# Optimization experiments

Measured on AMD Instinct MI355X. Metric: run time of the kernel, lower is better.

Reference implementation:

```python
"""Hybrid streaming-encoder block (Hymba-style parallel head groups, Conformer macaron FFNs, adaLN conditioning).

Inputs:
  x : (BATCH, SEQ, D_MODEL) float32 residual stream
  c : (BATCH, D_MODEL) float32 per-sequence conditioning vector
  plus all learned parameters (stacked over DEPTH).
Output:
  (BATCH, SEQ, D_MODEL) float32

Per layer:
  mod = silu(c) W_ada + b_ada -> (shift, scale, gate) for 3 sub-layers
  x += 1/2 * (1+g0) * SwiGLU_1(mod0(RMSNorm(x)))
  h = mod1(RMSNorm(x)); P = h W_in = [q|k|v|x_c|B|C]
     group A: chunked attention (own chunk + 8 previous chunks), QK-norm, clipped relative-position bias
     group B: B * causal_dwconv3(C * x_c)
  x += (1+g1) * W_out [RMSNorm(A) | RMSNorm(B)]
  x += 1/2 * (1+g2) * SwiGLU_2(mod2(RMSNorm(x)))
  x = RMSNorm(x)   (Conformer block-final norm)
"""
import jax, jax.numpy as jnp
from jax import lax

D_MODEL = 1024
BATCH = 8
SEQ = 8192
DEPTH = 1

CHUNK = 64
LEFT_CHUNKS = 8
BAND = (LEFT_CHUNKS + 1) * CHUNK
D_MIX = D_MODEL
D_ATTN = D_MIX // 2
D_CONV = D_MIX - D_ATTN
HEAD_DIM = 64
N_HEADS = D_ATTN // HEAD_DIM
CONV_WIDTH = 3
MAX_REL = 128
N_REL = 2 * MAX_REL + 1
D_FF = 2816
N_SUB = 3
FFN_RES = 0.5
EPS = 1e-6
NEG_INF = -1e30


def rms_norm(x, g):
    xf = x.astype(jnp.float32)
    y = xf * lax.rsqrt(jnp.mean(xf * xf, axis=-1, keepdims=True) + EPS)
    return (y * g.astype(jnp.float32)).astype(x.dtype)


def adaln_pre(x, g, shift, scale):
    return rms_norm(x, g) * (1.0 + scale[:, None, :]) + shift[:, None, :]


def swiglu(h, w_gu, w_down):
    gu = h @ w_gu
    g, u = jnp.split(gu, 2, axis=-1)
    return (jax.nn.silu(g) * u) @ w_down


def chunked_rel_attention(q, k, v, rel_bias):
    """q, k, v: (B, S, H, Dh); each query chunk attends to its own chunk and the 8 previous chunks."""
    B, S, H, Dh = q.shape
    nc = S // CHUNK
    pad = LEFT_CHUNKS * CHUNK
    k_pad = jnp.pad(k, ((0, 0), (pad, 0), (0, 0), (0, 0)))
    v_pad = jnp.pad(v, ((0, 0), (pad, 0), (0, 0), (0, 0)))
    q_chunks = q.reshape(B, nc, CHUNK, H, Dh).transpose(1, 0, 2, 3, 4)
    a = jnp.arange(CHUNK)[:, None]
    j = jnp.arange(BAND)[None, :]
    rel_idx = jnp.clip(j - pad - a, -MAX_REL, MAX_REL) + MAX_REL
    bias = rel_bias[:, rel_idx].astype(jnp.float32)
    sm_scale = HEAD_DIM ** -0.5

    def one_chunk(args):
        i, qc = args
        start = i * CHUNK
        kb = lax.dynamic_slice_in_dim(k_pad, start, BAND, axis=1)
        vb = lax.dynamic_slice_in_dim(v_pad, start, BAND, axis=1)
        s = jnp.einsum('bqhd,bkhd->bhqk', qc, kb,
                       preferred_element_type=jnp.float32) * sm_scale + bias
        key_pos = start - pad + jnp.arange(BAND)
        s = jnp.where((key_pos >= 0)[None, None, None, :], s, NEG_INF)
        p = jax.nn.softmax(s, axis=-1)
        return jnp.einsum('bhqk,bkhd->bqhd', p.astype(vb.dtype), vb)

    out = lax.map(one_chunk, (jnp.arange(nc), q_chunks))
    return out.transpose(1, 0, 2, 3, 4).reshape(B, S, H, Dh)


def causal_depthwise_conv(u, w_conv, b_conv):
    """u: (B, S, C); w_conv: (CONV_WIDTH, C); left-padded depthwise conv over positions."""
    ch = u.shape[-1]
    y = lax.conv_general_dilated(
        u, w_conv[:, None, :].astype(u.dtype), window_strides=(1,),
        padding=[(CONV_WIDTH - 1, 0)], dimension_numbers=('NWC', 'WIO', 'NWC'),
        feature_group_count=ch)
    return y + b_conv


def hybrid_mixer(h, w_in, q_norm_g, k_norm_g, rel_bias, w_conv, b_conv,
                 g_attn_out, g_conv_out, w_out):
    B, S, _ = h.shape
    proj = h @ w_in
    q, k, v, xc, gate_b, gate_c = jnp.split(
        proj, [D_ATTN, 2 * D_ATTN, 3 * D_ATTN, 3 * D_ATTN + D_CONV,
               3 * D_ATTN + 2 * D_CONV], axis=-1)
    q = rms_norm(q.reshape(B, S, N_HEADS, HEAD_DIM), q_norm_g)
    k = rms_norm(k.reshape(B, S, N_HEADS, HEAD_DIM), k_norm_g)
    v = v.reshape(B, S, N_HEADS, HEAD_DIM)
    y_attn = chunked_rel_attention(q, k, v, rel_bias).reshape(B, S, D_ATTN)
    y_conv = gate_b * causal_depthwise_conv(gate_c * xc, w_conv, b_conv)
    y = jnp.concatenate([rms_norm(y_attn, g_attn_out), rms_norm(y_conv, g_conv_out)], axis=-1)
    return y @ w_out


def setup_inputs(seed: int = 0) -> dict:
    key = jax.random.key(seed)
    ks = jax.random.split(key, 24)
    f32 = jnp.float32
    D, L = D_MODEL, DEPTH
    nrm = lambda k, shape, s: jax.random.normal(k, shape, f32) * s
    return {
        "x": nrm(ks[0], (BATCH, SEQ, D), 1.0),
        "c": nrm(ks[1], (BATCH, D), 1.0),
        "w_ada": nrm(ks[2], (L, D, N_SUB * 3 * D), 0.1 * D ** -0.5),
        "b_ada": nrm(ks[3], (L, N_SUB * 3 * D), 0.01),
        "g_norm": 1.0 + nrm(ks[4], (L, N_SUB, D), 0.02),
        "w_ffn1_in": nrm(ks[5], (L, D, 2 * D_FF), D ** -0.5),
        "w_ffn1_out": nrm(ks[6], (L, D_FF, D), D_FF ** -0.5),
        "w_in": nrm(ks[7], (L, D, 3 * D_ATTN + 3 * D_CONV), D ** -0.5),
        "q_norm_g": 1.0 + nrm(ks[8], (L, HEAD_DIM), 0.02),
        "k_norm_g": 1.0 + nrm(ks[9], (L, HEAD_DIM), 0.02),
        "rel_bias": nrm(ks[10], (L, N_HEADS, N_REL), 0.2),
        "w_conv": nrm(ks[11], (L, CONV_WIDTH, D_CONV), CONV_WIDTH ** -0.5),
        "b_conv": nrm(ks[12], (L, D_CONV), 0.01),
        "g_attn_out": 1.0 + nrm(ks[13], (L, D_ATTN), 0.02),
        "g_conv_out": 1.0 + nrm(ks[14], (L, D_CONV), 0.02),
        "w_out": nrm(ks[15], (L, D_MIX, D), D_MIX ** -0.5),
        "w_ffn2_in": nrm(ks[16], (L, D, 2 * D_FF), D ** -0.5),
        "w_ffn2_out": nrm(ks[17], (L, D_FF, D), D_FF ** -0.5),
        "g_final": 1.0 + nrm(ks[18], (L, D), 0.02),
    }


def reference(x, c, w_ada, b_ada, g_norm, w_ffn1_in, w_ffn1_out, w_in, q_norm_g,
              k_norm_g, rel_bias, w_conv, b_conv, g_attn_out, g_conv_out, w_out,
              w_ffn2_in, w_ffn2_out, g_final):
    B = x.shape[0]
    for l in range(DEPTH):
        mod = (jax.nn.silu(c) @ w_ada[l] + b_ada[l]).reshape(B, N_SUB, 3, D_MODEL)
        shift, scale, gate = mod[:, :, 0], mod[:, :, 1], mod[:, :, 2]
        h = adaln_pre(x, g_norm[l, 0], shift[:, 0], scale[:, 0])
        x = x + FFN_RES * (1.0 + gate[:, 0])[:, None, :] * swiglu(h, w_ffn1_in[l], w_ffn1_out[l])
        h = adaln_pre(x, g_norm[l, 1], shift[:, 1], scale[:, 1])
        y = hybrid_mixer(h, w_in[l], q_norm_g[l], k_norm_g[l], rel_bias[l], w_conv[l],
                         b_conv[l], g_attn_out[l], g_conv_out[l], w_out[l])
        x = x + (1.0 + gate[:, 1])[:, None, :] * y
        h = adaln_pre(x, g_norm[l, 2], shift[:, 2], scale[:, 2])
        x = x + FFN_RES * (1.0 + gate[:, 2])[:, None, :] * swiglu(h, w_ffn2_in[l], w_ffn2_out[l])
        x = rms_norm(x, g_final[l])
    return x
```

## Files before the change

kernel.hip:

```cpp
#include <hip/hip_runtime.h>
#include <hip/hip_cooperative_groups.h>
#include <cstdio>
#include <cstdint>
namespace cg = cooperative_groups;
namespace pg8 {
#define PG8_LAS __attribute__((address_space(3)))
typedef unsigned short bf16_t;
typedef short bf16x8 __attribute__((ext_vector_type(8)));
typedef float f32x4 __attribute__((ext_vector_type(4)));
typedef unsigned u32x4 __attribute__((ext_vector_type(4)));
constexpr int BM = 256, BK = 64, HALF = 128, HTB = HALF * BK * 2  , STAGE_BYTES = 8 * HTB, NXCD = 8, WGM = 8;

__host__ __device__ __forceinline__ int lds_byte(int r, int c) { const int st = (r >> 4) * 2 + (c >> 5), rr = r & 15, cc = c & 31, ob = rr * 64 + cc * 2; return st * 1024 + (ob ^ (((ob >> 9) & 1) << 5)); }
__host__ __device__ __forceinline__ void stage_rc(int b, int& R, int& C) { const int st = b / 1024, sb = b % 1024, swz = sb ^ (((sb >> 9) & 1) << 5); R = (st >> 1) * 16 + swz / 64; C = (st & 1) * 32 + (swz % 64) / 2; }
__host__ __device__ __forceinline__ int perm32(int rho) { const int n = rho >> 4, i = rho & 15; return 8 * (i >> 2) + 4 * n + (i & 3); }

struct Unit { int pm, pn; };
struct Gemm { const bf16_t* A; const bf16_t* Bt; int M, N, K; };

struct StaticOrder {
    int nM, nN, nwg, G, c;
    __host__ __device__ void init(int M, int N, int G_, int c_) { nM = M / BM; nN = N / BM; nwg = nM * nN; G = G_; c = c_; }
    __host__ __device__ bool next(int i, Unit& u) const {
        const long L = (long)i * G + c; if (L >= nwg) return false;
        int wgid = (int)L; { const int q = nwg / NXCD, r = nwg % NXCD, xcd = wgid % NXCD, off = wgid / NXCD; wgid = (xcd < r ? xcd * (q + 1) : r * (q + 1) + (xcd - r) * q) + off; }
        const int nig = WGM * nN, gid = wgid / nig, fm = gid * WGM, gsz = (nM - fm) < WGM ? (nM - fm) : WGM;
        u.pm = fm + ((wgid % nig) % gsz); u.pn = (wgid % nig) / gsz; return true;
    }
    __device__ __forceinline__ void a_ready(const Unit&) const {}
    __device__ __forceinline__ void done(const Unit&) const {}
};


#define PG8_GAS __attribute__((address_space(1)))
typedef float f32x2 __attribute__((ext_vector_type(2)));
typedef __bf16 bf16x2_t __attribute__((ext_vector_type(2)));
__device__ __forceinline__ unsigned cvtpk(float lo, float hi) { f32x2 v = {lo, hi}; bf16x2_t b = __builtin_convertvector(v, bf16x2_t); return __builtin_bit_cast(unsigned, b); }
__device__ __forceinline__ float silu_mul(float g, float u) { return g * u * __builtin_amdgcn_rcpf(1.0f + __builtin_amdgcn_exp2f(-1.4426950408889634f * g)); }

struct EpiSwiglu {
    static constexpr bool PERM = true, AFTER_DRAIN = false, MIDK = false;
    bf16_t* O; int ldc;
    __device__ __forceinline__ void operator()(const f32x4 (&acc)[2][2][4][2], const Unit& u, int wr, int wc, int fr, int fq) const {
        const int row0 = u.pm * BM + wr * 64 + fr, col0 = u.pn * HALF + wc * 32 + 8 * fq;
#pragma unroll
        for (int ai = 0; ai < 2; ++ai)
#pragma unroll
            for (int m = 0; m < 4; ++m) {
                bf16_t* p = O + (size_t)(row0 + ai * HALF + m * 16) * ldc + col0;
                const f32x4 g0 = acc[ai][0][m][0], g1 = acc[ai][0][m][1], u0 = acc[ai][1][m][0], u1 = acc[ai][1][m][1];
                u32x4 w;
                w.x = cvtpk(silu_mul(g0[0], u0[0]), silu_mul(g0[1], u0[1])); w.y = cvtpk(silu_mul(g0[2], u0[2]), silu_mul(g0[3], u0[3]));
                w.z = cvtpk(silu_mul(g1[0], u1[0]), silu_mul(g1[1], u1[1])); w.w = cvtpk(silu_mul(g1[2], u1[2]), silu_mul(g1[3], u1[3]));
                *(PG8_GAS u32x4*)p = w;
            }
    }
};
struct EpiResid {
    static constexpr bool PERM = true, AFTER_DRAIN = false, MIDK = true;
    const float* xin; bf16_t* xs; const float* mod; const float* ssq; const float* gnext; bf16_t* xn; float* outf; float* xbuf; unsigned* cnt; PG8_LAS unsigned char* ldx; int step, midk;
    __device__ __forceinline__ void mid(f32x4 (&acc)[2][2][4][2], const Unit& u, int wr, int fr_in) const {
        int fr = fr_in; asm volatile("" : "+v"(fr));
#pragma unroll
        for (int ai = 0; ai < 2; ++ai)
#pragma unroll
            for (int m = 0; m < 4; ++m) {
                const float s = 1.0f / sqrtf(((const PG8_GAS float*)ssq)[u.pm * BM + ai * HALF + wr * 64 + m * 16 + fr] * (1.0f / 512.0f) + 1e-6f);
#pragma unroll
                for (int bj = 0; bj < 2; ++bj)
#pragma unroll
                    for (int n = 0; n < 2; ++n) acc[ai][bj][m][n] = acc[ai][bj][m][n] * s;
            }
    }
    __device__ __forceinline__ void operator()(f32x4 (&acc)[2][2][4][2], const Unit& u, int wr_in, int wc_in, int fr_in, int fq_in) const {
        int wr = wr_in, wc = wc_in, fr = fr_in, fq = fq_in; asm volatile("" : "+s"(wr), "+s"(wc), "+v"(fr), "+v"(fq));
        const int b = (u.pm * BM) >> 13;
        const float* gp = mod + b * 9216 + step * 3072 + 2048; const float coef = step == 1 ? 1.0f : 0.5f;
        const float* basef = step == 0 ? xin : (const float*)nullptr;
        const int col0 = u.pn * BM + wc * 32 + 8 * fq;
        PG8_LAS float* P = (PG8_LAS float*)ldx;
        PG8_LAS float* S = (PG8_LAS float*)(ldx + 4096);
        PG8_LAS unsigned* flag = (PG8_LAS unsigned*)(ldx + 5120);
        {
            f32x4 gv[2][2];
#pragma unroll
            for (int bj = 0; bj < 2; ++bj)
#pragma unroll
                for (int n = 0; n < 2; ++n) gv[bj][n] = (*(const PG8_GAS f32x4*)(gp + col0 + bj * HALF + 4 * n) + 1.0f) * coef;
#pragma unroll
            for (int ai = 0; ai < 2; ++ai)
#pragma unroll
                for (int m = 0; m < 4; ++m) {
                    const int rt = ai * HALF + wr * 64 + m * 16 + fr;
                    const size_t off = (size_t)(u.pm * BM + rt) * 1024 + col0;
                    float ss = 0.f;
#pragma unroll
                    for (int bj = 0; bj < 2; ++bj) {
                        f32x4 b0, b1;
                        if (basef) { b0 = *(const PG8_GAS f32x4*)(basef + off + bj * HALF); b1 = *(const PG8_GAS f32x4*)(basef + off + bj * HALF + 4); }
                        else { const u32x4 w = *(const PG8_GAS u32x4*)(xs + off + bj * HALF);
                            b0 = (f32x4){__uint_as_float(w.x << 16), __uint_as_float(w.x & 0xffff0000u), __uint_as_float(w.y << 16), __uint_as_float(w.y & 0xffff0000u)};
                            b1 = (f32x4){__uint_as_float(w.z << 16), __uint_as_float(w.z & 0xffff0000u), __uint_as_float(w.w << 16), __uint_as_float(w.w & 0xffff0000u)}; }
                        const f32x4 o0 = b0 + gv[bj][0] * acc[ai][bj][m][0], o1 = b1 + gv[bj][1] * acc[ai][bj][m][1];
                        acc[ai][bj][m][0] = o0; acc[ai][bj][m][1] = o1;
                        ss += ((o0[0] * o0[0] + o0[1] * o0[1]) + (o0[2] * o0[2] + o0[3] * o0[3])) + ((o1[0] * o1[0] + o1[1] * o1[1]) + (o1[2] * o1[2] + o1[3] * o1[3]));
                        if (step < 2) { u32x4 w; w.x = cvtpk(o0[0], o0[1]); w.y = cvtpk(o0[2], o0[3]); w.z = cvtpk(o1[0], o1[1]); w.w = cvtpk(o1[2], o1[3]);
                            *(PG8_GAS u32x4*)(xs + off + bj * HALF) = w; }
                    }
                    ss += __shfl_xor(ss, 16); ss += __shfl_xor(ss, 32);
                    if (fq == 0) P[rt * 4 + wc] = ss;
                }
        }
        asm volatile("s_waitcnt lgkmcnt(0)" ::: "memory"); __builtin_amdgcn_s_barrier(); asm volatile("" ::: "memory");
        const int wid = wr * 4 + wc, lane = fq * 16 + fr;
        if (wid < 4) {
            const int row = wid * 64 + lane;
            const f32x4 pv = *(const PG8_LAS f32x4*)(P + row * 4);
            __hip_atomic_store((PG8_GAS float*)xbuf + ((size_t)(u.pm * BM + row) * 4 + u.pn), (pv[0] + pv[1]) + (pv[2] + pv[3]), __ATOMIC_RELAXED, __HIP_MEMORY_SCOPE_AGENT);
            asm volatile("s_waitcnt vmcnt(0)" ::: "memory");
            if (lane == 0) (void)__hip_atomic_fetch_add((PG8_GAS unsigned*)cnt + u.pm, 1u, __ATOMIC_RELAXED, __HIP_MEMORY_SCOPE_AGENT);
        }
        if (wid == 0) {
            unsigned spins = 0;
            while ((unsigned)__builtin_amdgcn_readfirstlane((int)__hip_atomic_load((PG8_GAS unsigned*)cnt + u.pm, __ATOMIC_RELAXED, __HIP_MEMORY_SCOPE_AGENT)) < 16u) {
                __builtin_amdgcn_s_sleep(2); if (++spins > (1u << 18)) break; }
            __builtin_amdgcn_fence(__ATOMIC_ACQUIRE, "agent");
            if (lane == 0) flag[0] = 1u;
        }
        asm volatile("s_waitcnt vmcnt(0) lgkmcnt(0)" ::: "memory"); __builtin_amdgcn_s_barrier(); asm volatile("" ::: "memory");
        if (wid < 4) {
            const int row = wid * 64 + lane;
            const PG8_GAS float* sl = (const PG8_GAS float*)xbuf + (size_t)(u.pm * BM + row) * 4;
            const float t0 = __hip_atomic_load(sl, __ATOMIC_RELAXED, __HIP_MEMORY_SCOPE_AGENT), t1 = __hip_atomic_load(sl + 1, __ATOMIC_RELAXED, __HIP_MEMORY_SCOPE_AGENT),
                        t2 = __hip_atomic_load(sl + 2, __ATOMIC_RELAXED, __HIP_MEMORY_SCOPE_AGENT), t3 = __hip_atomic_load(sl + 3, __ATOMIC_RELAXED, __HIP_MEMORY_SCOPE_AGENT);
            S[row] = 1.0f / sqrtf(((t0 + t1) + (t2 + t3)) * (1.0f / 1024.0f) + 1e-6f);
        }
        asm volatile("s_waitcnt vmcnt(0) lgkmcnt(0)" ::: "memory"); __builtin_amdgcn_s_barrier(); asm volatile("" ::: "memory");
        if (step < 2) {
            const float* mb = mod + b * 9216 + (step + 1) * 3072;
#pragma unroll
            for (int bj = 0; bj < 2; ++bj) {
                const int c = col0 + bj * HALF;
                const f32x4 g0 = *(const PG8_GAS f32x4*)(gnext + c) * (*(const PG8_GAS f32x4*)(mb + 1024 + c) + 1.0f), g1 = *(const PG8_GAS f32x4*)(gnext + c + 4) * (*(const PG8_GAS f32x4*)(mb + 1024 + c + 4) + 1.0f);
                const f32x4 h0 = *(const PG8_GAS f32x4*)(mb + c), h1 = *(const PG8_GAS f32x4*)(mb + c + 4);
#pragma unroll
                for (int ai = 0; ai < 2; ++ai)
#pragma unroll
                    for (int m = 0; m < 4; ++m) {
                        const int rt = ai * HALF + wr * 64 + m * 16 + fr; const float rs = S[rt];
                        const f32x4 y0 = acc[ai][bj][m][0] * rs * g0 + h0, y1 = acc[ai][bj][m][1] * rs * g1 + h1;
                        u32x4 w; w.x = cvtpk(y0[0], y0[1]); w.y = cvtpk(y0[2], y0[3]); w.z = cvtpk(y1[0], y1[1]); w.w = cvtpk(y1[2], y1[3]);
                        *(PG8_GAS u32x4*)(xn + (size_t)(u.pm * BM + rt) * 1024 + c) = w;
                    }
            }
        } else {
#pragma unroll
            for (int bj = 0; bj < 2; ++bj) {
                const int c = col0 + bj * HALF;
                const f32x4 g0 = *(const PG8_GAS f32x4*)(gnext + c), g1 = *(const PG8_GAS f32x4*)(gnext + c + 4);
#pragma unroll
                for (int ai = 0; ai < 2; ++ai)
#pragma unroll
                    for (int m = 0; m < 4; ++m) {
                        const int rt = ai * HALF + wr * 64 + m * 16 + fr; const float rs = S[rt];
                        PG8_GAS f32x4* op = (PG8_GAS f32x4*)(outf + (size_t)(u.pm * BM + rt) * 1024 + c);
                        op[0] = acc[ai][bj][m][0] * rs * g0; op[1] = acc[ai][bj][m][1] * rs * g1;
                    }
            }
        }
        asm volatile("s_waitcnt lgkmcnt(0)" ::: "memory"); __builtin_amdgcn_s_barrier(); asm volatile("" ::: "memory");
    }
};
struct EpiProj {
    static constexpr bool PERM = true, AFTER_DRAIN = false, MIDK = false;
    bf16_t* O; const float* gq; const float* gk;
    __device__ __forceinline__ void operator()(const f32x4 (&acc)[2][2][4][2], const Unit& u, int wr, int wc, int fr, int fq) const {
        const int row0 = u.pm * BM + wr * 64 + fr, colh = u.pn * BM + wc * 64 + 8 * fq;
        if (u.pn < 4) {
            const float* g = (u.pn < 2) ? gq : gk; const float sc = (u.pn < 2) ? 0.125f * 1.4426950408889634f : 1.0f;
            f32x4 gv[2][2];
#pragma unroll
            for (int bj = 0; bj < 2; ++bj)
#pragma unroll
                for (int n = 0; n < 2; ++n) gv[bj][n] = *(const PG8_GAS f32x4*)(g + 32 * bj + 8 * fq + 4 * n) * sc;
#pragma unroll
            for (int ai = 0; ai < 2; ++ai)
#pragma unroll
                for (int m = 0; m < 4; ++m) {
                    float ss = 0.f;
#pragma unroll
                    for (int bj = 0; bj < 2; ++bj)
#pragma unroll
                        for (int n = 0; n < 2; ++n) { const f32x4 x = acc[ai][bj][m][n]; ss += (x[0] * x[0] + x[1] * x[1]) + (x[2] * x[2] + x[3] * x[3]); }
                    ss += __shfl_xor(ss, 16); ss += __shfl_xor(ss, 32);
                    const float rstd = 1.0f / sqrtf(ss * (1.0f / 64.0f) + 1e-6f);
                    bf16_t* p = O + (size_t)(row0 + ai * HALF + m * 16) * 3072 + colh;
#pragma unroll
                    for (int bj = 0; bj < 2; ++bj) {
                        const f32x4 v0 = acc[ai][bj][m][0] * rstd * gv[bj][0], v1 = acc[ai][bj][m][1] * rstd * gv[bj][1];
                        u32x4 w; w.x = cvtpk(v0[0], v0[1]); w.y = cvtpk(v0[2], v0[3]); w.z = cvtpk(v1[0], v1[1]); w.w = cvtpk(v1[2], v1[3]);
                        *(PG8_GAS u32x4*)(p + 32 * bj) = w;
                    }
                }
        } else {
#pragma unroll
            for (int ai = 0; ai < 2; ++ai)
#pragma unroll
                for (int m = 0; m < 4; ++m) {
                    bf16_t* p = O + (size_t)(row0 + ai * HALF + m * 16) * 3072 + colh;
#pragma unroll
                    for (int bj = 0; bj < 2; ++bj) {
                        const f32x4 v0 = acc[ai][bj][m][0], v1 = acc[ai][bj][m][1];
                        u32x4 w; w.x = cvtpk(v0[0], v0[1]); w.y = cvtpk(v0[2], v0[3]); w.z = cvtpk(v1[0], v1[1]); w.w = cvtpk(v1[2], v1[3]);
                        *(PG8_GAS u32x4*)(p + 32 * bj) = w;
                    }
                }
        }
    }
};

template <class Epi, class Sched, bool ALIGN_EPI = false, bool SP2 = false>
__device__ __forceinline__ void gemm_phase(PG8_LAS unsigned char* lds, const Gemm g, const Sched& S, const Epi& E, const int tid) {
    const int  wid = __builtin_amdgcn_readfirstlane(tid >> 6), lane = tid & 63, wr = wid >> 2, wc = wid & 3, fr = lane & 15, fq = lane >> 4;
    const int K = g.K, nt = K / BK;
    unsigned voffA[2], voffB[2];
#pragma unroll
    for (int i = 0; i < 2; ++i) { int R, C; stage_rc(tid * 16 + i * 8192, R, C); const int Rb = Epi::PERM ? ((R & ~31) + perm32(R & 31)) : R;
        voffA[i] = (unsigned)(R * K + C) * 2u; voffB[i] = (unsigned)(Rb * K + C) * 2u; }
    const size_t kstep = (size_t)(BK * 2);
    const size_t hstep = (size_t)HALF * K * 2;
    const size_t tstep = 2 * hstep;
    const unsigned ldsw = (unsigned)wid * 1024u;
    const int aoff = lds_byte(wr * 64 + fr, fq * 8), boff = lds_byte(wc * 32 + fr, fq * 8);
#define PG8_SA(b, h) (((b) * 2 + (h)) * HTB)
#define PG8_SB(b, h) ((4 + (b) * 2 + (h)) * HTB)
#define PG8_STAGE(bufoff, gbase, voff) do { _Pragma("unroll") for (int _i = 0; _i < 2; ++_i) \
        __builtin_amdgcn_global_load_lds((const unsigned*)((const char*)(gbase) + (voff)[_i]), (PG8_LAS unsigned*)(lds + (bufoff) + ldsw + _i * 8192), 16, 0, 0); } while (0)
#define PG8_LDA(dst, b, h) do { _Pragma("unroll") for (int m = 0; m < 4; ++m) _Pragma("unroll") for (int k = 0; k < 2; ++k) dst[m][k] = *(const PG8_LAS bf16x8*)(lds + PG8_SA(b, h) + aoff + m * 2048 + k * 1024); } while (0)
#define PG8_LDB(dst, b, h) do { _Pragma("unroll") for (int n = 0; n < 2; ++n) _Pragma("unroll") for (int k = 0; k < 2; ++k) dst[n][k] = *(const PG8_LAS bf16x8*)(lds + PG8_SB(b, h) + boff + n * 2048 + k * 1024); } while (0)
#define PG8_MMA(ai, bj, At, Bt) do { __builtin_amdgcn_s_setprio(1); _Pragma("unroll") for (int m = 0; m < 4; ++m) _Pragma("unroll") for (int n = 0; n < 2; ++n) _Pragma("unroll") for (int k = 0; k < 2; ++k) \
        acc[ai][bj][m][n] = __builtin_amdgcn_mfma_f32_16x16x32_bf16(Bt[n][k], At[m][k], acc[ai][bj][m][n], 0, 0, 0); __builtin_amdgcn_s_setprio(0); } while (0)
#define PG8_WAIT_V(n) asm volatile("s_waitcnt vmcnt(" #n ")" ::: "memory")
#define PG8_WAIT_L(n) asm volatile("s_waitcnt lgkmcnt(" #n ")" ::: "memory")
#define PG8_BAR __builtin_amdgcn_s_barrier()
#define PG8_SCHED __builtin_amdgcn_sched_barrier(0)
    Unit cur, nxt; int ui = 0;
    if (!S.next(0, cur)) return;
    f32x4 acc[2][2][4][2];
#pragma unroll
    for (int a = 0; a < 2; ++a)
#pragma unroll
        for (int b = 0; b < 2; ++b)
#pragma unroll
// ... 46 lines not shown
            PG8_WAIT_V(6); PG8_BAR; PG8_MMA(1, 1, At, B1); PG8_BAR;
            PG8_LDB(B0, 1, 0); PG8_SCHED; PG8_LDA(At, 1, 0); PG8_STAGE(PG8_SA(0, 1), a2 + hstep, voffA);
            PG8_WAIT_L(8); PG8_BAR; PG8_WAIT_L(0); PG8_MMA(0, 0, At, B0); PG8_BAR; PG8_SCHED;
            PG8_LDB(B1, 1, 1); PG8_STAGE(PG8_SB(1, 0), b3, voffB);
            PG8_BAR; PG8_WAIT_L(0); PG8_MMA(0, 1, At, B1); PG8_BAR;
            PG8_LDA(At, 1, 1); PG8_STAGE(PG8_SA(1, 0), a3, voffA);
            PG8_BAR; PG8_WAIT_L(0); PG8_MMA(1, 0, At, B0); PG8_BAR; PG8_SCHED;
            PG8_STAGE(PG8_SB(1, 1), b3 + hstep, voffB);
            PG8_WAIT_V(6); PG8_BAR; PG8_MMA(1, 1, At, B1); PG8_BAR;
            }
        }
        if constexpr (ALIGN_EPI) { if (wr == 0) PG8_BAR; }
        if constexpr (!Epi::AFTER_DRAIN) { E(acc, cur, wr, wc, fr, fq); S.done(cur); }
        if (!has_next) break;
#pragma unroll
        for (int a = 0; a < 2; ++a)
#pragma unroll
            for (int b = 0; b < 2; ++b)
#pragma unroll
                for (int m = 0; m < 4; ++m)
#pragma unroll
                    for (int n = 0; n < 2; ++n) acc[a][b][m][n] = (f32x4){0.f, 0.f, 0.f, 0.f};
        cur = nxt; cA = nA; cB = nB; ++ui;
        if constexpr (ALIGN_EPI) { if (wr == 1) PG8_BAR; }
    }
    PG8_WAIT_V(0);
    if constexpr (!ALIGN_EPI) { if (wr == 0) PG8_BAR; }
    PG8_BAR;
    if constexpr (Epi::AFTER_DRAIN) { E.fused(acc, cur, wr, wc, fr, fq, lds, wid, lane); S.done(cur); }
#undef PG8_SA
#undef PG8_SB
#undef PG8_STAGE
#undef PG8_LDA
#undef PG8_LDB
#undef PG8_MMA
#undef PG8_WAIT_V
#undef PG8_WAIT_L
#undef PG8_BAR
#undef PG8_SCHED
}
}

#define LAS __attribute__((address_space(3)))
typedef unsigned short bf16;
typedef float f32x4 __attribute__((ext_vector_type(4)));
typedef short bf16x8 __attribute__((ext_vector_type(8)));
typedef unsigned u32x4 __attribute__((ext_vector_type(4)));
typedef unsigned u32x2 __attribute__((ext_vector_type(2)));
using pg8::cvtpk;

#ifndef KN_NORM
#define KN_NORM 1
#endif
#ifndef KN_UP
#define KN_UP 1
#endif
#ifndef KN_PROJ
#define KN_PROJ 1
#endif
#ifndef KN_ATT
#define KN_ATT 1
#endif
#ifndef KN_CONV
#define KN_CONV 1
#endif
#ifndef KN_RES0
#define KN_RES0 1
#endif
#ifndef KN_SYNC
#define KN_SYNC 0
#endif
constexpr int NWAVES = 8;
constexpr int BATCH = 8, SEQ = 8192, D = 1024, DFF = 2816, NPROJ = 3072, M = BATCH * SEQ;
constexpr int NMOD = 9216;
constexpr float EPS = 1e-6f;
constexpr float L2E = 1.4426950408889634f;
constexpr int LDS_BYTES = 147456;

constexpr size_t MiB = 1u << 20;
constexpr size_t WS_MOD = 0;
constexpr size_t MOD_BYTES = (size_t)BATCH * NMOD * 4;
constexpr size_t WS_BAR = 512 * 1024;
constexpr size_t WS_SSQ = 576 * 1024;
constexpr size_t WS_CNT = 960 * 1024;
constexpr size_t CTL_ZERO_BYTES = 1 * MiB;
constexpr size_t WS_W1IN = 2 * MiB, WS_W1OUT = 13 * MiB, WS_WIN = 19 * MiB, WS_WOUT = 25 * MiB, WS_W2IN = 27 * MiB, WS_W2OUT = 38 * MiB;
constexpr size_t WS_XN = 64 * MiB;
constexpr size_t WS_ACT = 192 * MiB;
constexpr size_t WS_XS = 576 * MiB;
constexpr size_t WS_XN2 = 704 * MiB;
constexpr size_t WS_XBUF = 832 * MiB;
constexpr size_t WS_END = 835 * MiB;

__device__ __forceinline__ int fresh_lane() { int z = 0; asm volatile("" : "+v"(z)); return (int)__builtin_amdgcn_mbcnt_hi(~0u, __builtin_amdgcn_mbcnt_lo(~0u, (unsigned)z)); }
__device__ __forceinline__ int launder_s(int v) { asm volatile("" : "+s"(v)); return v; }
__device__ __forceinline__ int launder_v(int v) { asm volatile("" : "+v"(v)); return v; }
__device__ __forceinline__ int opaque_zero() { int z = 0; asm volatile("" : "+s"(z)); return z; }
template <class T> __device__ __forceinline__ T* launder(T* p) { asm volatile("" : "+s"(p)); return p; }
#define GAS __attribute__((address_space(1)))
template <class T> __device__ __forceinline__ GAS T* gp(T* p) { return (GAS T*)p; }
__device__ __forceinline__ float wave_sum(float v) {
#pragma unroll
    for (int o = 1; o < 64; o <<= 1) v += __shfl_xor(v, o);
    return v;
}
__device__ __forceinline__ float wave_max(float v) {
#pragma unroll
    for (int o = 1; o < 64; o <<= 1) v = fmaxf(v, __shfl_xor(v, o));
    return v;
}
__device__ __forceinline__ float bf_lo(unsigned w) { return __uint_as_float(w << 16); }
__device__ __forceinline__ float bf_hi(unsigned w) { return __uint_as_float(w & 0xffff0000u); }

__device__ __forceinline__ void transpose_item(const float* W, int K, int N, bf16* WT, int k0, int n0, int drow0, LAS float* scr, int lane, const float* kscale = nullptr) {
    {
        f32x4 w[8]; const int c4 = lane & 7, r8 = lane >> 3;
#pragma unroll
        for (int i = 0; i < 8; ++i) w[i] = *(const GAS f32x4*)(W + (size_t)(k0 + 8 * i + r8) * N + n0 + 4 * c4);
#pragma unroll
        for (int i = 0; i < 8; ++i) { const int kk = 8 * i + r8; f32x4 v = w[i]; if (kscale) v = v * ((const GAS float*)kscale)[k0 + kk];
            LAS float* d = scr + kk * 33 + 4 * c4; d[0] = v[0]; d[1] = v[1]; d[2] = v[2]; d[3] = v[3]; }
    }
    asm volatile("s_waitcnt lgkmcnt(0)" ::: "memory");
    const int c = lane & 7;
#pragma unroll
    for (int j = 0; j < 4; ++j) { const int n = (lane >> 3) + 8 * j; const LAS float* s = scr + (8 * c) * 33 + n;
        u32x4 o; o.x = cvtpk(s[0 * 33], s[1 * 33]); o.y = cvtpk(s[2 * 33], s[3 * 33]); o.z = cvtpk(s[4 * 33], s[5 * 33]); o.w = cvtpk(s[6 * 33], s[7 * 33]);
        *(GAS u32x4*)(WT + (size_t)(drow0 + n) * K + k0 + 8 * c) = o; }
    asm volatile("s_waitcnt lgkmcnt(0)" ::: "memory");
}
__device__ __forceinline__ int drow_plain(int n0) { return n0; }
__device__ __forceinline__ int drow_swiglu(int n0) { return n0 < DFF ? (n0 >> 7) * 256 + (n0 & 127) : ((n0 - DFF) >> 7) * 256 + 128 + ((n0 - DFF) & 127); }
__device__ __forceinline__ int drow_proj(int n0) { const int L = n0 & 255; return (n0 & ~255) + 128 * ((L >> 5) & 1) + 32 * (L >> 6); }

template <int R> __device__ __forceinline__ void norm_rows_bf16(const float* x, bf16* o, int m0, int rstride, const float* g, const float* shift, const float* scale, int lane) {
    f32x4 v[R][4]; float s[R];
#pragma unroll
    for (int r = 0; r < R; ++r) { const GAS f32x4* xr = (const GAS f32x4*)(x + (size_t)(m0 + r * rstride) * D) + lane;
#pragma unroll
        for (int j = 0; j < 4; ++j) v[r][j] = xr[64 * j]; }
#pragma unroll
    for (int r = 0; r < R; ++r) { s[r] = 0.f;
#pragma unroll
        for (int j = 0; j < 4; ++j) s[r] += (v[r][j].x * v[r][j].x + v[r][j].y * v[r][j].y) + (v[r][j].z * v[r][j].z + v[r][j].w * v[r][j].w); }
#pragma unroll
    for (int of = 1; of < 64; of <<= 1) {
#pragma unroll
        for (int r = 0; r < R; ++r) s[r] += __shfl_xor(s[r], of); }
#pragma unroll
    for (int j = 0; j < 4; ++j) {
        const f32x4 gg = ((const GAS f32x4*)g)[lane + 64 * j], sh = ((const GAS f32x4*)shift)[lane + 64 * j], sc = ((const GAS f32x4*)scale)[lane + 64 * j];
        const f32x4 gs = gg * (sc + 1.0f);
#pragma unroll
        for (int r = 0; r < R; ++r) {
            const float rstd = 1.0f / sqrtf(s[r] * (1.0f / D) + EPS);
            const f32x4 y = v[r][j] * rstd * gs + sh;
            u32x2 w; w.x = cvtpk(y.x, y.y); w.y = cvtpk(y.z, y.w); ((GAS u32x2*)(o + (size_t)(m0 + r * rstride) * D) + lane)[64 * j] = w;
        }
    }
}
template <int R> __device__ __forceinline__ void final_norm_rows(float* x, int m0, int rstride, const float* g, int lane) {
    f32x4 v[R][4]; float s[R];
#pragma unroll
    for (int r = 0; r < R; ++r) { const GAS f32x4* xr = (const GAS f32x4*)(x + (size_t)(m0 + r * rstride) * D) + lane;
#pragma unroll
        for (int j = 0; j < 4; ++j) v[r][j] = xr[64 * j]; }
#pragma unroll
    for (int r = 0; r < R; ++r) { s[r] = 0.f;
#pragma unroll
        for (int j = 0; j < 4; ++j) s[r] += (v[r][j].x * v[r][j].x + v[r][j].y * v[r][j].y) + (v[r][j].z * v[r][j].z + v[r][j].w * v[r][j].w); }
#pragma unroll
    for (int of = 1; of < 64; of <<= 1) {
#pragma unroll
        for (int r = 0; r < R; ++r) s[r] += __shfl_xor(s[r], of); }
#pragma unroll
// ... 293 lines not shown
    XcdBarrier b = b_in; b.x = (unsigned)launder_s(__builtin_amdgcn_readfirstlane((int)b_in.x)); b.bar = launder(b_in.bar);
    asm volatile("s_waitcnt vmcnt(0)" ::: "memory");
    __syncthreads();
    if (is_t0) {
        unsigned* bar = b.bar;
        __builtin_amdgcn_s_waitcnt(0);
        unsigned nloc = b.st[0], nx = b.st[1];
        if (nloc == 0u) { xcd_barrier_complete(bar, b.x, nloc, nx); b.st[0] = nloc; b.st[1] = nx; }
        const unsigned old = xb_add(&bar[XB_XSUB(b.x)], 1u);
        const unsigned gen = old / nloc;
        if (old + 1u == (gen + 1u) * nloc) {
            __builtin_amdgcn_fence(__ATOMIC_RELEASE, "agent");
            asm volatile("s_waitcnt vmcnt(0)" ::: "memory");
            const unsigned og = xb_add(&bar[XB_TOP], 1u);
            const unsigned tg = og / nx;
            if (og + 1u == (tg + 1u) * nx) xb_add(&bar[XB_TOPGEN], 1u);
            else XB_SPIN(xb_ld(&bar[XB_TOPGEN]) == tg, bar);
            __builtin_amdgcn_fence(__ATOMIC_ACQUIRE, "agent");
            xb_add(&bar[XB_XGEN(b.x)], 1u);
            asm volatile("s_waitcnt vmcnt(0)" ::: "memory");
        } else {
            XB_SPIN(xb_ld(&bar[XB_XGEN(b.x)]) == gen, bar);
            __builtin_amdgcn_fence(__ATOMIC_ACQUIRE, "agent");
            asm volatile("s_waitcnt vmcnt(0)" ::: "memory");
        }
    }
    __syncthreads();
}

struct Args {
    const float *x, *c, *w_ada, *b_ada, *g_norm, *w_ffn1_in, *w_ffn1_out, *w_in, *q_norm_g, *k_norm_g, *rel_bias, *w_conv, *b_conv, *g_attn_out, *g_conv_out, *w_out, *w_ffn2_in, *w_ffn2_out, *g_final;
    float* out; unsigned char* ws;
    int rep_norm, rep_up, rep_proj, rep_att, rep_conv, rep_res0, rep_sync, pad;
};

__global__ void __launch_bounds__(NWAVES * 64, 2) fwd_megakernel(Args a_unused) {
#define KARG(f) (kargp[opaque_zero()].f)
    typedef const __attribute__((address_space(4))) Args* kargp_t;
    const kargp_t kargp = (kargp_t)__builtin_amdgcn_kernarg_segment_ptr();
    extern __shared__ __attribute__((aligned(16))) unsigned char lds_raw[];
    cg::grid_group grid = cg::this_grid();
    LAS unsigned char* lds = (LAS unsigned char*)lds_raw;
    const int wave = __builtin_amdgcn_readfirstlane((int)threadIdx.x >> 6);
#define FRESH_LANE() fresh_lane()
#define FRESH_TID() (launder_s(wave) * 64 + fresh_lane())
    constexpr int G = 256; const int bx = blockIdx.x;
    const int gw = bx * NWAVES + wave, NGW = G * NWAVES;
    unsigned char* ws = KARG(ws);
    float* mod = (float*)(ws + WS_MOD);
#define GRID_BAR() xcd_barrier(xbar, FRESH_TID() == 0)
    volatile LAS unsigned* bst = (volatile LAS unsigned*)(lds + 131072 + 64);
    { const int t0 = FRESH_TID(); if (t0 < 2) bst[t0] = 0u; }
    __syncthreads();
    const XcdBarrier xbar = xcd_barrier_post((unsigned*)(ws + WS_BAR), bst);

    {
        const int it = wave * G + bx;
        if (wave < 3 && it < 16 * 36) mod_item(KARG(c), KARG(w_ada), KARG(b_ada), mod, it, FRESH_LANE());
    }
    if (KARG(rep_sync) < 0) grid.sync();
    GRID_BAR();
    {
        constexpr int I_IN = (D / 64) * (2 * DFF / 32), I_OUT = (DFF / 64) * (D / 32), I_PROJ = (D / 64) * (NPROJ / 32), I_WO = (D / 64) * (D / 32);
        constexpr int NITEMS = 2 * I_IN + 2 * I_OUT + I_PROJ + I_WO;
        LAS float* scr = (LAS float*)(lds + wave * 16384); const int lane = FRESH_LANE();
        for (int it = gw; it < NITEMS; it += NGW) {
            int r = it;
            if (r < 2 * I_IN) { const int f = r >= I_IN; r -= f * I_IN; const int nblk = 2 * DFF / 32, kb = r / nblk, nb = r % nblk;
                transpose_item(f ? KARG(w_ffn2_in) : KARG(w_ffn1_in), D, 2 * DFF, (bf16*)(ws + (f ? WS_W2IN : WS_W1IN)), 64 * kb, 32 * nb, drow_swiglu(32 * nb), scr, lane); continue; } r -= 2 * I_IN;
            if (r < 2 * I_OUT) { const int f = r >= I_OUT; r -= f * I_OUT; const int nblk = D / 32, kb = r / nblk, nb = r % nblk;
                transpose_item(f ? KARG(w_ffn2_out) : KARG(w_ffn1_out), DFF, D, (bf16*)(ws + (f ? WS_W2OUT : WS_W1OUT)), 64 * kb, 32 * nb, drow_plain(32 * nb), scr, lane); continue; } r -= 2 * I_OUT;
            if (r < I_PROJ) { const int nblk = NPROJ / 32, kb = r / nblk, nb = r % nblk;
                transpose_item(KARG(w_in), D, NPROJ, (bf16*)(ws + WS_WIN), 64 * kb, 32 * nb, drow_proj(32 * nb), scr, lane); continue; } r -= I_PROJ;
            { const int nblk = D / 32, kb = r / nblk, nb = r % nblk;
                transpose_item(KARG(w_out), D, D, (bf16*)(ws + WS_WOUT), 64 * kb, 32 * nb, drow_plain(32 * nb), scr, lane, kb < 8 ? KARG(g_attn_out) : nullptr); }
        }
    }

    for (int step = 0; step < 3; ++step) {
        unsigned char* wsl = launder(ws);
        float* modl = (float*)(wsl + WS_MOD);
        {
            bf16* XNl = (bf16*)(wsl + WS_XN); const int ln = FRESH_LANE();
            if (step == 0) { const float* xin = launder(KARG(x));
                for (int rep = 0; rep < KARG(rep_norm); ++rep)
                for (int it = 0, m = gw; it < M / (4 * NGW); ++it, m += 4 * NGW) {
                    const float* mb = modl + (m >> 13) * NMOD + step * 3072;
                    norm_rows_bf16<4>(xin, XNl, m, NGW, KARG(g_norm) + step * D, mb, mb + 1024, ln); }
            }
        }
        if (step == 0) GRID_BAR();
        const bf16* A2; const bf16* B2; int K2;
        if (step != 1) {
            unsigned char* w2 = launder(wsl);
            pg8::Gemm g{(const bf16*)(w2 + (step == 0 ? WS_XN : WS_XN2)), (const bf16*)(w2 + (step == 0 ? WS_W1IN : WS_W2IN)), M, 2 * DFF, D}; pg8::StaticOrder S; S.init(M, 2 * DFF, G, bx);
            pg8::EpiSwiglu E{(bf16*)(w2 + WS_ACT), DFF};
            for (int rep = 0; rep < KARG(rep_up); ++rep)
            pg8::gemm_phase<pg8::EpiSwiglu, pg8::StaticOrder, true, true>(lds, g, S, E, FRESH_TID());
            GRID_BAR();
            A2 = (const bf16*)(wsl + WS_ACT); B2 = (const bf16*)(wsl + (step == 0 ? WS_W1OUT : WS_W2OUT)); K2 = DFF;
        } else {
            {
                unsigned char* w2 = launder(wsl);
                pg8::Gemm g{(const bf16*)(w2 + WS_XN), (const bf16*)(w2 + WS_WIN), M, NPROJ, D}; pg8::StaticOrder S; S.init(M, NPROJ, G, bx);
                pg8::EpiProj E{(bf16*)(w2 + WS_ACT), KARG(q_norm_g), KARG(k_norm_g)};
                for (int rep = 0; rep < KARG(rep_proj); ++rep)
                pg8::gemm_phase<pg8::EpiProj, pg8::StaticOrder, true, true>(lds, g, S, E, FRESH_TID());
            }
            GRID_BAR();
            {
                unsigned char* w2 = launder(wsl); const int ln = FRESH_LANE();
                const int vcu = (G % 8 == 0) ? (bx % 8) * (G / 8) + bx / 8 : bx;
                float* ssq = (float*)(w2 + WS_SSQ);
                attn_bias_table(lds, KARG(rel_bias), KARG(q_norm_g), KARG(k_norm_g), ((vcu * 4) >> 4) & 7, FRESH_LANE(), FRESH_TID());
                for (int rep = 0; rep < KARG(rep_att); ++rep)
                for (int j = 0; j < 4; ++j) {
                    const int uu = vcu * 4 + j;
                    attn_unit(lds, (const bf16*)(w2 + WS_ACT), (bf16*)(w2 + WS_XN), rep == 0 ? ssq : ssq + M, KARG(rel_bias), KARG(q_norm_g), KARG(k_norm_g), uu >> 7, (uu >> 4) & 7, 8 * (uu & 15), wave, FRESH_LANE(), FRESH_TID());
                }
                for (int rep = 0; rep < KARG(rep_conv); ++rep)
                for (int uu = vcu * 4; uu < vcu * 4 + 4; ++uu)
                    conv_unit((const bf16*)(w2 + WS_ACT), (bf16*)(w2 + WS_XN), KARG(w_conv), KARG(b_conv), KARG(g_conv_out), uu >> 7, uu & 127, wave, FRESH_LANE());
            }
            GRID_BAR();
            A2 = (const bf16*)(wsl + WS_XN); B2 = (const bf16*)(wsl + WS_WOUT); K2 = D;
        }
        {
            pg8::Gemm g{launder(A2), launder(B2), M, D, K2}; pg8::StaticOrder S; S.init(M, D, G, bx);
            pg8::EpiResid E{launder(KARG(x)), (bf16*)(wsl + WS_XS), launder(modl), (const float*)(wsl + WS_SSQ), step < 2 ? KARG(g_norm) + (step + 1) * D : KARG(g_final),
                            (bf16*)(wsl + (step == 0 ? WS_XN : WS_XN2)), launder(KARG(out)), (float*)(wsl + WS_XBUF) + (size_t)step * M * 4, (unsigned*)(wsl + WS_CNT) + step * 256, lds + 131072 + 1024, step, step == 1 ? 8 : -1};
            for (int rep = 0; rep < (step == 0 ? KARG(rep_res0) : 1); ++rep)
            pg8::gemm_phase<pg8::EpiResid, pg8::StaticOrder, true, true>(lds, g, S, E, FRESH_TID());
        }
        if (step < 2) GRID_BAR();
        for (int rep = 0; rep < KARG(rep_sync); ++rep) GRID_BAR();
    }
}

extern "C" void kernel_launch(void* const* d_in, const int* in_sizes, int n_in, void* d_out, int out_size, void* d_ws, size_t ws_size, hipStream_t stream) {
    static int grid = 0;
    if (grid == 0) {
        if (n_in != 19 || out_size != M * D || ws_size < WS_END) { fprintf(stderr, "kernel_launch: unexpected shapes (n_in %d out %d ws %zu)\n", n_in, out_size, ws_size); grid = -1; return; }
        int dev = 0, cus = 0, per_cu = 0;
        (void)hipGetDevice(&dev);
        (void)hipDeviceGetAttribute(&cus, hipDeviceAttributeMultiprocessorCount, dev);
        if (hipFuncSetAttribute((const void*)fwd_megakernel, hipFuncAttributeMaxDynamicSharedMemorySize, LDS_BYTES) != hipSuccess) { fprintf(stderr, "kernel_launch: hipFuncSetAttribute failed\n"); grid = -1; return; }
        if (hipOccupancyMaxActiveBlocksPerMultiprocessor(&per_cu, (const void*)fwd_megakernel, NWAVES * 64, LDS_BYTES) != hipSuccess || per_cu < 1) { fprintf(stderr, "kernel_launch: occupancy query says %d\n", per_cu); per_cu = 1; }
        (void)hipGetLastError();
        grid = cus * per_cu;
        if (grid > 256) grid = 256;
        if (grid != 256) { fprintf(stderr, "kernel_launch: this kernel is built for a 256-workgroup grid, got %d; nothing launched\n", grid); grid = -1; return; }
        fprintf(stderr, "kernel_launch: grid %d (cus %d per_cu %d)\n", grid, cus, per_cu);
    }
    if (grid < 0) return;
    (void)hipMemsetAsync((char*)d_ws + WS_MOD, 0, CTL_ZERO_BYTES, stream);
    Args a{};
    const float** ap = (const float**)&a;
    for (int i = 0; i < 19; ++i) ap[i] = (const float*)d_in[i];
    a.out = (float*)d_out; a.ws = (unsigned char*)d_ws;
    a.rep_norm = KN_NORM; a.rep_up = KN_UP; a.rep_proj = KN_PROJ; a.rep_att = KN_ATT; a.rep_conv = KN_CONV; a.rep_res0 = KN_RES0; a.rep_sync = KN_SYNC; a.pad = 0;
    void* args[] = {&a};
    hipError_t e = hipLaunchCooperativeKernel((const void*)fwd_megakernel, dim3(grid), dim3(NWAVES * 64), args, LDS_BYTES, stream);
    if (e != hipSuccess) fprintf(stderr, "cooperative launch failed: %s (grid %d)\n", hipGetErrorString(e), grid);
}
```

Baseline: 2.989 ms.

## Unfuse residual-epilogue RMSNorm into separate grid-wide norm passes

Removes the residual GEMM epilogue's cross-workgroup row-norm reduction, which used atomic partial sums, a counter spin-wait and a second normalize-and-store pass. The epilogue now only writes the updated residual in bf16. The next sub-layer's adaLN norm, and a new final norm pass that writes the fp32 output, each run as standalone row-norm loops after a grid barrier. This removes the per-tile spin synchronisation and the extra workspace buffers. In exchange it adds extra full passes over the residual, an extra grid barrier, and a final output derived from a bf16 residual rather than the fp32 accumulator.

```diff
diff --git a/kernel.hip b/kernel.hip
--- a/kernel.hip
+++ b/kernel.hip
@@ -58,7 +58,7 @@
 };
 struct EpiResid {
     static constexpr bool PERM = true, AFTER_DRAIN = false, MIDK = true;
-    const float* xin; bf16_t* xs; const float* mod; const float* ssq; const float* gnext; bf16_t* xn; float* outf; float* xbuf; unsigned* cnt; PG8_LAS unsigned char* ldx; int step, midk;
+    const float* xin; bf16_t* xs; const float* mod; const float* ssq; int step, midk;
     __device__ __forceinline__ void mid(f32x4 (&acc)[2][2][4][2], const Unit& u, int wr, int fr_in) const {
         int fr = fr_in; asm volatile("" : "+v"(fr));
 #pragma unroll
@@ -72,103 +72,33 @@
                     for (int n = 0; n < 2; ++n) acc[ai][bj][m][n] = acc[ai][bj][m][n] * s;
             }
     }
-    __device__ __forceinline__ void operator()(f32x4 (&acc)[2][2][4][2], const Unit& u, int wr_in, int wc_in, int fr_in, int fq_in) const {
-        int wr = wr_in, wc = wc_in, fr = fr_in, fq = fq_in; asm volatile("" : "+s"(wr), "+s"(wc), "+v"(fr), "+v"(fq));
+    __device__ __forceinline__ void operator()(const f32x4 (&acc)[2][2][4][2], const Unit& u, int wr, int wc, int fr, int fq) const {
         const int b = (u.pm * BM) >> 13;
         const float* gp = mod + b * 9216 + step * 3072 + 2048; const float coef = step == 1 ? 1.0f : 0.5f;
-        const float* basef = step == 0 ? xin : (const float*)nullptr;
+        const float* basef = step == 0 ? xin : (const float*)nullptr; const bf16_t* baseb = xs; bf16_t* out = xs;
         const int col0 = u.pn * BM + wc * 32 + 8 * fq;
-        PG8_LAS float* P = (PG8_LAS float*)ldx;
-        PG8_LAS float* S = (PG8_LAS float*)(ldx + 4096);
-        PG8_LAS unsigned* flag = (PG8_LAS unsigned*)(ldx + 5120);
-        {
-            f32x4 gv[2][2];
-#pragma unroll
-            for (int bj = 0; bj < 2; ++bj)
-#pragma unroll
-                for (int n = 0; n < 2; ++n) gv[bj][n] = (*(const PG8_GAS f32x4*)(gp + col0 + bj * HALF + 4 * n) + 1.0f) * coef;
-#pragma unroll
-            for (int ai = 0; ai < 2; ++ai)
-#pragma unroll
-                for (int m = 0; m < 4; ++m) {
-                    const int rt = ai * HALF + wr * 64 + m * 16 + fr;
-                    const size_t off = (size_t)(u.pm * BM + rt) * 1024 + col0;
-                    float ss = 0.f;
-#pragma unroll
-                    for (int bj = 0; bj < 2; ++bj) {
-                        f32x4 b0, b1;
-                        if (basef) { b0 = *(const PG8_GAS f32x4*)(basef + off + bj * HALF); b1 = *(const PG8_GAS f32x4*)(basef + off + bj * HALF + 4); }
-                        else { const u32x4 w = *(const PG8_GAS u32x4*)(xs + off + bj * HALF);
-                            b0 = (f32x4){__uint_as_float(w.x << 16), __uint_as_float(w.x & 0xffff0000u), __uint_as_float(w.y << 16), __uint_as_float(w.y & 0xffff0000u)};
-                            b1 = (f32x4){__uint_as_float(w.z << 16), __uint_as_float(w.z & 0xffff0000u), __uint_as_float(w.w << 16), __uint_as_float(w.w & 0xffff0000u)}; }
-                        const f32x4 o0 = b0 + gv[bj][0] * acc[ai][bj][m][0], o1 = b1 + gv[bj][1] * acc[ai][bj][m][1];
-                        acc[ai][bj][m][0] = o0; acc[ai][bj][m][1] = o1;
-                        ss += ((o0[0] * o0[0] + o0[1] * o0[1]) + (o0[2] * o0[2] + o0[3] * o0[3])) + ((o1[0] * o1[0] + o1[1] * o1[1]) + (o1[2] * o1[2] + o1[3] * o1[3]));
-                        if (step < 2) { u32x4 w; w.x = cvtpk(o0[0], o0[1]); w.y = cvtpk(o0[2], o0[3]); w.z = cvtpk(o1[0], o1[1]); w.w = cvtpk(o1[2], o1[3]);
-                            *(PG8_GAS u32x4*)(xs + off + bj * HALF) = w; }
-                    }
-                    ss += __shfl_xor(ss, 16); ss += __shfl_xor(ss, 32);
-                    if (fq == 0) P[rt * 4 + wc] = ss;
+        f32x4 gv[2][2];
+#pragma unroll
+        for (int bj = 0; bj < 2; ++bj)
+#pragma unroll
+            for (int n = 0; n < 2; ++n) gv[bj][n] = (*(const PG8_GAS f32x4*)(gp + col0 + bj * HALF + 4 * n) + 1.0f) * coef;
+#pragma unroll
+        for (int ai = 0; ai < 2; ++ai)
+#pragma unroll
+            for (int m = 0; m < 4; ++m) {
+                const size_t off = (size_t)(u.pm * BM + ai * HALF + wr * 64 + m * 16 + fr) * 1024 + col0;
+#pragma unroll
+                for (int bj = 0; bj < 2; ++bj) {
+                    f32x4 b0, b1;
+                    if (basef) { b0 = *(const PG8_GAS f32x4*)(basef + off + bj * HALF); b1 = *(const PG8_GAS f32x4*)(basef + off + bj * HALF + 4); }
+                    else { const u32x4 w = *(const PG8_GAS u32x4*)(baseb + off + bj * HALF);
+                        b0 = (f32x4){__uint_as_float(w.x << 16), __uint_as_float(w.x & 0xffff0000u), __uint_as_float(w.y << 16), __uint_as_float(w.y & 0xffff0000u)};
+                        b1 = (f32x4){__uint_as_float(w.z << 16), __uint_as_float(w.z & 0xffff0000u), __uint_as_float(w.w << 16), __uint_as_float(w.w & 0xffff0000u)}; }
+                    const f32x4 o0 = b0 + gv[bj][0] * acc[ai][bj][m][0], o1 = b1 + gv[bj][1] * acc[ai][bj][m][1];
+                    u32x4 w; w.x = cvtpk(o0[0], o0[1]); w.y = cvtpk(o0[2], o0[3]); w.z = cvtpk(o1[0], o1[1]); w.w = cvtpk(o1[2], o1[3]);
+                    *(PG8_GAS u32x4*)(out + off + bj * HALF) = w;
                 }
-        }
-        asm volatile("s_waitcnt lgkmcnt(0)" ::: "memory"); __builtin_amdgcn_s_barrier(); asm volatile("" ::: "memory");
-        const int wid = wr * 4 + wc, lane = fq * 16 + fr;
-        if (wid < 4) {
-            const int row = wid * 64 + lane;
-            const f32x4 pv = *(const PG8_LAS f32x4*)(P + row * 4);
-            __hip_atomic_store((PG8_GAS float*)xbuf + ((size_t)(u.pm * BM + row) * 4 + u.pn), (pv[0] + pv[1]) + (pv[2] + pv[3]), __ATOMIC_RELAXED, __HIP_MEMORY_SCOPE_AGENT);
-            asm volatile("s_waitcnt vmcnt(0)" ::: "memory");
-            if (lane == 0) (void)__hip_atomic_fetch_add((PG8_GAS unsigned*)cnt + u.pm, 1u, __ATOMIC_RELAXED, __HIP_MEMORY_SCOPE_AGENT);
-        }
-        if (wid == 0) {
-            unsigned spins = 0;
-            while ((unsigned)__builtin_amdgcn_readfirstlane((int)__hip_atomic_load((PG8_GAS unsigned*)cnt + u.pm, __ATOMIC_RELAXED, __HIP_MEMORY_SCOPE_AGENT)) < 16u) {
-                __builtin_amdgcn_s_sleep(2); if (++spins > (1u << 18)) break; }
-            __builtin_amdgcn_fence(__ATOMIC_ACQUIRE, "agent");
-            if (lane == 0) flag[0] = 1u;
-        }
-        asm volatile("s_waitcnt vmcnt(0) lgkmcnt(0)" ::: "memory"); __builtin_amdgcn_s_barrier(); asm volatile("" ::: "memory");
-        if (wid < 4) {
-            const int row = wid * 64 + lane;
-            const PG8_GAS float* sl = (const PG8_GAS float*)xbuf + (size_t)(u.pm * BM + row) * 4;
-            const float t0 = __hip_atomic_load(sl, __ATOMIC_RELAXED, __HIP_MEMORY_SCOPE_AGENT), t1 = __hip_atomic_load(sl + 1, __ATOMIC_RELAXED, __HIP_MEMORY_SCOPE_AGENT),
-                        t2 = __hip_atomic_load(sl + 2, __ATOMIC_RELAXED, __HIP_MEMORY_SCOPE_AGENT), t3 = __hip_atomic_load(sl + 3, __ATOMIC_RELAXED, __HIP_MEMORY_SCOPE_AGENT);
-            S[row] = 1.0f / sqrtf(((t0 + t1) + (t2 + t3)) * (1.0f / 1024.0f) + 1e-6f);
-        }
-        asm volatile("s_waitcnt vmcnt(0) lgkmcnt(0)" ::: "memory"); __builtin_amdgcn_s_barrier(); asm volatile("" ::: "memory");
-        if (step < 2) {
-            const float* mb = mod + b * 9216 + (step + 1) * 3072;
-#pragma unroll
-            for (int bj = 0; bj < 2; ++bj) {
-                const int c = col0 + bj * HALF;
-                const f32x4 g0 = *(const PG8_GAS f32x4*)(gnext + c) * (*(const PG8_GAS f32x4*)(mb + 1024 + c) + 1.0f), g1 = *(const PG8_GAS f32x4*)(gnext + c + 4) * (*(const PG8_GAS f32x4*)(mb + 1024 + c + 4) + 1.0f);
-                const f32x4 h0 = *(const PG8_GAS f32x4*)(mb + c), h1 = *(const PG8_GAS f32x4*)(mb + c + 4);
-#pragma unroll
-                for (int ai = 0; ai < 2; ++ai)
-#pragma unroll
-                    for (int m = 0; m < 4; ++m) {
-                        const int rt = ai * HALF + wr * 64 + m * 16 + fr; const float rs = S[rt];
-                        const f32x4 y0 = acc[ai][bj][m][0] * rs * g0 + h0, y1 = acc[ai][bj][m][1] * rs * g1 + h1;
-                        u32x4 w; w.x = cvtpk(y0[0], y0[1]); w.y = cvtpk(y0[2], y0[3]); w.z = cvtpk(y1[0], y1[1]); w.w = cvtpk(y1[2], y1[3]);
-                        *(PG8_GAS u32x4*)(xn + (size_t)(u.pm * BM + rt) * 1024 + c) = w;
-                    }
             }
-        } else {
-#pragma unroll
-            for (int bj = 0; bj < 2; ++bj) {
-                const int c = col0 + bj * HALF;
-                const f32x4 g0 = *(const PG8_GAS f32x4*)(gnext + c), g1 = *(const PG8_GAS f32x4*)(gnext + c + 4);
-#pragma unroll
-                for (int ai = 0; ai < 2; ++ai)
-#pragma unroll
-                    for (int m = 0; m < 4; ++m) {
-                        const int rt = ai * HALF + wr * 64 + m * 16 + fr; const float rs = S[rt];
-                        PG8_GAS f32x4* op = (PG8_GAS f32x4*)(outf + (size_t)(u.pm * BM + rt) * 1024 + c);
-                        op[0] = acc[ai][bj][m][0] * rs * g0; op[1] = acc[ai][bj][m][1] * rs * g1;
-                    }
-            }
-        }
-        asm volatile("s_waitcnt lgkmcnt(0)" ::: "memory"); __builtin_amdgcn_s_barrier(); asm volatile("" ::: "memory");
     }
 };
 struct EpiProj {
@@ -381,15 +311,12 @@
 constexpr size_t MOD_BYTES = (size_t)BATCH * NMOD * 4;
 constexpr size_t WS_BAR = 512 * 1024;
 constexpr size_t WS_SSQ = 576 * 1024;
-constexpr size_t WS_CNT = 960 * 1024;
 constexpr size_t CTL_ZERO_BYTES = 1 * MiB;
 constexpr size_t WS_W1IN = 2 * MiB, WS_W1OUT = 13 * MiB, WS_WIN = 19 * MiB, WS_WOUT = 25 * MiB, WS_W2IN = 27 * MiB, WS_W2OUT = 38 * MiB;
 constexpr size_t WS_XN = 64 * MiB;
 constexpr size_t WS_ACT = 192 * MiB;
 constexpr size_t WS_XS = 576 * MiB;
-constexpr size_t WS_XN2 = 704 * MiB;
-constexpr size_t WS_XBUF = 832 * MiB;
-constexpr size_t WS_END = 835 * MiB;
+constexpr size_t WS_END = 704 * MiB;
 
 __device__ __forceinline__ int fresh_lane() { int z = 0; asm volatile("" : "+v"(z)); return (int)__builtin_amdgcn_mbcnt_hi(~0u, __builtin_amdgcn_mbcnt_lo(~0u, (unsigned)z)); }
 __device__ __forceinline__ int launder_s(int v) { asm volatile("" : "+s"(v)); return v; }
@@ -849,18 +776,22 @@
         float* modl = (float*)(wsl + WS_MOD);
         {
             bf16* XNl = (bf16*)(wsl + WS_XN); const int ln = FRESH_LANE();
+            for (int rep = 0; rep < KARG(rep_norm); ++rep) {
             if (step == 0) { const float* xin = launder(KARG(x));
-                for (int rep = 0; rep < KARG(rep_norm); ++rep)
                 for (int it = 0, m = gw; it < M / (4 * NGW); ++it, m += 4 * NGW) {
                     const float* mb = modl + (m >> 13) * NMOD + step * 3072;
                     norm_rows_bf16<4>(xin, XNl, m, NGW, KARG(g_norm) + step * D, mb, mb + 1024, ln); }
-            }
-        }
-        if (step == 0) GRID_BAR();
+            } else { const bf16* xs = (const bf16*)(wsl + WS_XS);
+                for (int it = 0, m = gw; it < M / (4 * NGW); ++it, m += 4 * NGW) {
+                    const float* mb = modl + (m >> 13) * NMOD + step * 3072;
+                    norm_rows_bf16in<4>(xs, XNl, m, NGW, KARG(g_norm) + step * D, mb, mb + 1024, ln); }
+            } }
+        }
+        GRID_BAR();
         const bf16* A2; const bf16* B2; int K2;
         if (step != 1) {
             unsigned char* w2 = launder(wsl);
-            pg8::Gemm g{(const bf16*)(w2 + (step == 0 ? WS_XN : WS_XN2)), (const bf16*)(w2 + (step == 0 ? WS_W1IN : WS_W2IN)), M, 2 * DFF, D}; pg8::StaticOrder S; S.init(M, 2 * DFF, G, bx);
+            pg8::Gemm g{(const bf16*)(w2 + WS_XN), (const bf16*)(w2 + (step == 0 ? WS_W1IN : WS_W2IN)), M, 2 * DFF, D}; pg8::StaticOrder S; S.init(M, 2 * DFF, G, bx);
             pg8::EpiSwiglu E{(bf16*)(w2 + WS_ACT), DFF};
             for (int rep = 0; rep < KARG(rep_up); ++rep)
             pg8::gemm_phase<pg8::EpiSwiglu, pg8::StaticOrder, true, true>(lds, g, S, E, FRESH_TID());
@@ -894,14 +825,14 @@
         }
         {
             pg8::Gemm g{launder(A2), launder(B2), M, D, K2}; pg8::StaticOrder S; S.init(M, D, G, bx);
-            pg8::EpiResid E{launder(KARG(x)), (bf16*)(wsl + WS_XS), launder(modl), (const float*)(wsl + WS_SSQ), step < 2 ? KARG(g_norm) + (step + 1) * D : KARG(g_final),
-                            (bf16*)(wsl + (step == 0 ? WS_XN : WS_XN2)), launder(KARG(out)), (float*)(wsl + WS_XBUF) + (size_t)step * M * 4, (unsigned*)(wsl + WS_CNT) + step * 256, lds + 131072 + 1024, step, step == 1 ? 8 : -1};
+            pg8::EpiResid E{launder(KARG(x)), (bf16*)(wsl + WS_XS), launder(modl), (const float*)(wsl + WS_SSQ), step, step == 1 ? 8 : -1};
             for (int rep = 0; rep < (step == 0 ? KARG(rep_res0) : 1); ++rep)
             pg8::gemm_phase<pg8::EpiResid, pg8::StaticOrder, true, true>(lds, g, S, E, FRESH_TID());
         }
-        if (step < 2) GRID_BAR();
+        GRID_BAR();
         for (int rep = 0; rep < KARG(rep_sync); ++rep) GRID_BAR();
     }
+    { float* outp = launder(KARG(out)); const bf16* xs = (const bf16*)(launder(ws) + WS_XS); const int ln = FRESH_LANE(); for (int it = 0, m = gw; it < M / (4 * NGW); ++it, m += 4 * NGW) final_norm_rows_bf16in<4>(xs, outp, m, NGW, KARG(g_final), ln); }
 }
 
 extern "C" void kernel_launch(void* const* d_in, const int* in_sizes, int n_in, void* d_out, int out_size, void* d_ws, size_t ws_size, hipStream_t stream) {
```

Measured after the change: 2.997 ms, median of 2. Within noise of the previous version (+0.2%).
